# Performance work log

Measured on AMD Instinct MI355X. Metric: run time of the kernel, lower is better.

Reference implementation:

```python
"""Hybrid decoder layer: parallel gated token-mixer branches followed by a convolutional gated MLP.

Sub-layer 1 (token mixing): pre-RMSNorm + adaLN shift/scale from the conditioning vector c. A single
combined input projection yields the columns of every head group: MLA (compressed query latent,
compressed KV latent, shared decoupled rotary key), differential attention (q, k, v), and the
per-channel branch-gate logits. Each branch is projected back to D_MODEL, the branches are merged
by per-channel sigmoid gates, one output projection follows, then an adaLN gated residual add.
Sub-layer 2 (channel mixing): pre-RMSNorm + adaLN, gated MLP with a causal depthwise convolution
(width 3) over positions between the up-projection and the SiLU gate, adaLN gated residual add.

Inputs:  x (BATCH, SEQ, D_MODEL) f32, c (BATCH, D_MODEL) f32, positions (BATCH, SEQ) int32,
         per-layer parameters stacked on a leading DEPTH axis.
Output:  (BATCH, SEQ, D_MODEL).
"""
import math
import jax, jax.numpy as jnp
from jax import lax
import numpy as np

D_MODEL = 2048
BATCH = 4
SEQ = 4096
DEPTH = 1

ROPE_THETA = 10000.0
NORM_EPS = 1e-6
Q_BLOCK = 128
NEG_INF = -1e30

MLA_HEADS = 8
MLA_NOPE_DIM = 128
MLA_ROPE_DIM = 64
MLA_QK_DIM = MLA_NOPE_DIM + MLA_ROPE_DIM
MLA_V_DIM = 128
MLA_Q_RANK = 512
MLA_KV_RANK = 256

DIFF_HEADS = 8
DIFF_HEAD_DIM = 64
DIFF_V_DIM = 2 * DIFF_HEAD_DIM

D_FF = 5632
CONV_WIDTH = 3

N_BRANCHES = 2
IN_SPLITS = (
    MLA_Q_RANK,
    MLA_KV_RANK,
    MLA_ROPE_DIM,
    DIFF_HEADS * 2 * DIFF_HEAD_DIM,
    DIFF_HEADS * 2 * DIFF_HEAD_DIM,
    DIFF_HEADS * DIFF_V_DIM,
    N_BRANCHES * D_MODEL,
)
IN_WIDTH = sum(IN_SPLITS)
MIX_WIDTH_MLA = MLA_HEADS * MLA_V_DIM
MIX_WIDTH_DIFF = DIFF_HEADS * DIFF_V_DIM


def rms_norm(x, g):
    xf = x.astype(jnp.float32)
    y = xf * lax.rsqrt(jnp.mean(xf * xf, axis=-1, keepdims=True) + NORM_EPS)
    return (y * g.astype(jnp.float32)).astype(x.dtype)


def rope(x, positions):
    d = x.shape[-1]
    inv_freq = ROPE_THETA ** (-jnp.arange(0, d, 2, dtype=jnp.float32) / d)
    ang = positions.astype(jnp.float32)[..., None] * inv_freq
    cos = jnp.cos(ang)[:, :, None, :]
    sin = jnp.sin(ang)[:, :, None, :]
    xf = x.astype(jnp.float32)
    x1, x2 = xf[..., : d // 2], xf[..., d // 2:]
    return jnp.concatenate([x1 * cos - x2 * sin, x2 * cos + x1 * sin], axis=-1).astype(x.dtype)


def _causal_mask(i, seq):
    q_idx = i * Q_BLOCK + jnp.arange(Q_BLOCK)
    return (q_idx[:, None] >= jnp.arange(seq)[None, :])[None, None]


def _unblock(o):
    nb, b, q, h, dv = o.shape
    return jnp.moveaxis(o, 0, 1).reshape(b, nb * q, h, dv)


def causal_softmax_attention(q, k, v):
    seq = q.shape[1]
    scale = q.shape[-1] ** -0.5

    def one_block(i):
        qi = lax.dynamic_slice_in_dim(q, i * Q_BLOCK, Q_BLOCK, axis=1)
        s = jnp.einsum('bqhd,bkhd->bhqk', qi, k).astype(jnp.float32) * scale
        p = jax.nn.softmax(jnp.where(_causal_mask(i, seq), s, NEG_INF), axis=-1)
        return jnp.einsum('bhqk,bkhd->bqhd', p.astype(v.dtype), v)

    return _unblock(lax.map(one_block, jnp.arange(seq // Q_BLOCK)))


def causal_differential_attention(q1, q2, k1, k2, v, lam):
    seq = q1.shape[1]
    scale = q1.shape[-1] ** -0.5

    def one_block(i):
        mask = _causal_mask(i, seq)
        q1i = lax.dynamic_slice_in_dim(q1, i * Q_BLOCK, Q_BLOCK, axis=1)
        q2i = lax.dynamic_slice_in_dim(q2, i * Q_BLOCK, Q_BLOCK, axis=1)
        s1 = jnp.einsum('bqhd,bkhd->bhqk', q1i, k1).astype(jnp.float32) * scale
        s2 = jnp.einsum('bqhd,bkhd->bhqk', q2i, k2).astype(jnp.float32) * scale
        p1 = jax.nn.softmax(jnp.where(mask, s1, NEG_INF), axis=-1)
        p2 = jax.nn.softmax(jnp.where(mask, s2, NEG_INF), axis=-1)
        w = p1 - lam * p2
        return jnp.einsum('bhqk,bkhd->bqhd', w.astype(v.dtype), v)

    return _unblock(lax.map(one_block, jnp.arange(seq // Q_BLOCK)))


def causal_depthwise_conv(u, w, b):
    k = w.shape[0]
    seq = u.shape[1]
    up = jnp.pad(u, ((0, 0), (k - 1, 0), (0, 0)))
    return b + sum(up[:, j:j + seq, :] * w[j] for j in range(k))


def hybrid_layer(layer, x, c, positions, w_ada, b_ada, g_norm1, w_in, b_gate, g_q_lat, w_q_up,
                 g_kv_lat, w_kv_up, g_q_mla, g_k_mla, w_o_mla, g_q_diff, g_k_diff, lam_q1, lam_k1,
                 lam_q2, lam_k2, g_sub_diff, w_o_diff, w_out, g_norm2, w_up, conv_w, conv_b, w_down):
    b_, s_, _ = x.shape
    lambda_init = 0.8 - 0.6 * math.exp(-0.3 * layer)

    mod = jnp.einsum('bd,de->be', jax.nn.silu(c), w_ada) + b_ada
    shift1, scale1, gate1, shift2, scale2, gate2 = jnp.split(mod[:, None, :], 6, axis=-1)

    h = rms_norm(x, g_norm1) * (1.0 + scale1) + shift1
    proj = jnp.einsum('bsd,de->bse', h, w_in)
    offsets = [int(o) for o in np.cumsum(IN_SPLITS)[:-1]]
    q_lat, kv_lat, k_pe, dq, dk, dv, gate_logits = jnp.split(proj, offsets, axis=-1)

    q = jnp.einsum('bsr,re->bse', rms_norm(q_lat, g_q_lat), w_q_up)
    q = q.reshape(b_, s_, MLA_HEADS, MLA_QK_DIM)
    kv = jnp.einsum('bsr,re->bse', rms_norm(kv_lat, g_kv_lat), w_kv_up)
    kv = kv.reshape(b_, s_, MLA_HEADS, MLA_NOPE_DIM + MLA_V_DIM)
    k_nope, v_mla = kv[..., :MLA_NOPE_DIM], kv[..., MLA_NOPE_DIM:]
    q_nope = rms_norm(q[..., :MLA_NOPE_DIM], g_q_mla[:MLA_NOPE_DIM])
    q_pe = rope(rms_norm(q[..., MLA_NOPE_DIM:], g_q_mla[MLA_NOPE_DIM:]), positions)
    k_nope = rms_norm(k_nope, g_k_mla[:MLA_NOPE_DIM])
    k_pe = rope(rms_norm(k_pe[:, :, None, :], g_k_mla[MLA_NOPE_DIM:]), positions)
    k_pe = jnp.broadcast_to(k_pe, (b_, s_, MLA_HEADS, MLA_ROPE_DIM))
    q_mla = jnp.concatenate([q_nope, q_pe], axis=-1)
    k_mla = jnp.concatenate([k_nope, k_pe], axis=-1)
    o_mla = causal_softmax_attention(q_mla, k_mla, v_mla).reshape(b_, s_, MIX_WIDTH_MLA)
    o_mla = jnp.einsum('bse,ed->bsd', o_mla, w_o_mla)

    dq = rope(rms_norm(dq.reshape(b_, s_, 2 * DIFF_HEADS, DIFF_HEAD_DIM), g_q_diff), positions)
    dk = rope(rms_norm(dk.reshape(b_, s_, 2 * DIFF_HEADS, DIFF_HEAD_DIM), g_k_diff), positions)
    dq = dq.reshape(b_, s_, DIFF_HEADS, 2, DIFF_HEAD_DIM)
    dk = dk.reshape(b_, s_, DIFF_HEADS, 2, DIFF_HEAD_DIM)
    dv = dv.reshape(b_, s_, DIFF_HEADS, DIFF_V_DIM)
    f32 = jnp.float32
    lam = (jnp.exp(jnp.sum(lam_q1.astype(f32) * lam_k1.astype(f32)))
           - jnp.exp(jnp.sum(lam_q2.astype(f32) * lam_k2.astype(f32))) + lambda_init)
    o_diff = causal_differential_attention(dq[..., 0, :], dq[..., 1, :], dk[..., 0, :], dk[..., 1, :], dv, lam)
    o_diff = rms_norm(o_diff, g_sub_diff) * (1.0 - lambda_init)
    o_diff = jnp.einsum('bse,ed->bsd', o_diff.reshape(b_, s_, MIX_WIDTH_DIFF), w_o_diff)

    g_a, g_b = jnp.split(jax.nn.sigmoid(gate_logits + b_gate), N_BRANCHES, axis=-1)
    mixed = g_a * o_mla + g_b * o_diff
    x = x + gate1 * jnp.einsum('bsd,de->bse', mixed, w_out)

    h2 = rms_norm(x, g_norm2) * (1.0 + scale2) + shift2
    u = jnp.einsum('bsd,df->bsf', h2, w_up)
    u = causal_depthwise_conv(u, conv_w, conv_b)
    val, gte = jnp.split(u, 2, axis=-1)
    y = jnp.einsum('bsf,fd->bsd', jax.nn.silu(gte) * val, w_down)
    return x + gate2 * y


def setup_inputs(seed: int = 0) -> dict:
    key = jax.random.key(seed)
    ks = iter(jax.random.split(key, 40))

    def w(shape, fan_in, gain=1.0):
        return jax.random.normal(next(ks), (DEPTH,) + shape, jnp.float32) * (gain * fan_in ** -0.5)

    def gain(n):
        return 1.0 + 0.02 * jax.random.normal(next(ks), (DEPTH, n), jnp.float32)

    def bias(shape, s=0.02):
        return s * jax.random.normal(next(ks), (DEPTH,) + shape, jnp.float32)

    x = jax.random.normal(next(ks), (BATCH, SEQ, D_MODEL), jnp.float32)
    c = jax.random.normal(next(ks), (BATCH, D_MODEL), jnp.float32)
    offset = jax.random.randint(next(ks), (BATCH, 1), 0, 1024, dtype=jnp.int32)
    positions = (jnp.arange(SEQ, dtype=jnp.int32)[None, :] + offset).astype(jnp.int32)
    return {
        "x": x,
        "c": c,
        "positions": positions,
        "w_ada": w((D_MODEL, 6 * D_MODEL), D_MODEL, 0.5),
        "b_ada": bias((6 * D_MODEL,)),
        "g_norm1": gain(D_MODEL),
        "w_in": w((D_MODEL, IN_WIDTH), D_MODEL),
        "b_gate": bias((N_BRANCHES * D_MODEL,)),
        "g_q_lat": gain(MLA_Q_RANK),
        "w_q_up": w((MLA_Q_RANK, MLA_HEADS * MLA_QK_DIM), MLA_Q_RANK),
        "g_kv_lat": gain(MLA_KV_RANK),
        "w_kv_up": w((MLA_KV_RANK, MLA_HEADS * (MLA_NOPE_DIM + MLA_V_DIM)), MLA_KV_RANK),
        "g_q_mla": gain(MLA_QK_DIM),
        "g_k_mla": gain(MLA_QK_DIM),
        "w_o_mla": w((MIX_WIDTH_MLA, D_MODEL), MIX_WIDTH_MLA),
        "g_q_diff": gain(DIFF_HEAD_DIM),
        "g_k_diff": gain(DIFF_HEAD_DIM),
        "lam_q1": bias((DIFF_HEAD_DIM,), 0.1),
        "lam_k1": bias((DIFF_HEAD_DIM,), 0.1),
        "lam_q2": bias((DIFF_HEAD_DIM,), 0.1),
        "lam_k2": bias((DIFF_HEAD_DIM,), 0.1),
        "g_sub_diff": gain(DIFF_V_DIM),
        "w_o_diff": w((MIX_WIDTH_DIFF, D_MODEL), MIX_WIDTH_DIFF),
        "w_out": w((D_MODEL, D_MODEL), D_MODEL),
        "g_norm2": gain(D_MODEL),
        "w_up": w((D_MODEL, 2 * D_FF), D_MODEL),
        "conv_w": w((CONV_WIDTH, 2 * D_FF), CONV_WIDTH),
        "conv_b": bias((2 * D_FF,)),
        "w_down": w((D_FF, D_MODEL), D_FF),
    }


def reference(x, c, positions, w_ada, b_ada, g_norm1, w_in, b_gate, g_q_lat, w_q_up, g_kv_lat,
              w_kv_up, g_q_mla, g_k_mla, w_o_mla, g_q_diff, g_k_diff, lam_q1, lam_k1, lam_q2, lam_k2,
              g_sub_diff, w_o_diff, w_out, g_norm2, w_up, conv_w, conv_b, w_down):
    for l in range(DEPTH):
        x = hybrid_layer(l, x, c, positions, w_ada[l], b_ada[l], g_norm1[l], w_in[l], b_gate[l],
                         g_q_lat[l], w_q_up[l], g_kv_lat[l], w_kv_up[l], g_q_mla[l], g_k_mla[l],
                         w_o_mla[l], g_q_diff[l], g_k_diff[l], lam_q1[l], lam_k1[l], lam_q2[l],
                         lam_k2[l], g_sub_diff[l], w_o_diff[l], w_out[l], g_norm2[l], w_up[l],
                         conv_w[l], conv_b[l], w_down[l])
    return x
```

## Files before the change

kernel.hip:

```cpp
#include <hip/hip_runtime.h>
#include <hip/hip_cooperative_groups.h>
#include <cstdio>
#include <cstdint>
namespace cg = cooperative_groups;

#define LAS __attribute__((address_space(3)))
typedef unsigned short bf16_t;
typedef short bf16x8 __attribute__((ext_vector_type(8)));
typedef float f32x4 __attribute__((ext_vector_type(4)));
typedef float f32x16 __attribute__((ext_vector_type(16)));
typedef unsigned u32x4 __attribute__((ext_vector_type(4)));
typedef unsigned u32x2 __attribute__((ext_vector_type(2)));

constexpr int NB = 4, SEQ = 4096, DM = 2048, MT = NB * SEQ;
constexpr int DFF = 5632, NUP = 2 * DFF;
constexpr int R_KVL = 512, R_KPE = 768, R_DQ = 832, R_DK = 1856, R_DV = 2880, R_END = 3904;
constexpr int RP = 4096;
constexpr float EPS = 1e-6f;
constexpr float LOG2E = 1.4426950408889634f;
constexpr float QS_MLA = 0.07216878364870322f * LOG2E;
constexpr float QS_DIFF = 0.125f * LOG2E;
constexpr float LAMBDA_INIT = 0.2f;

constexpr size_t MiB = 1u << 20;
// ... 36 lines not shown
__device__ __forceinline__ float rope_invf(int i) { return __builtin_amdgcn_exp2f(-(float)i * (13.287712379549449f / 32.0f)); }
__device__ __forceinline__ void rope_cs2(float posf, float invf, float& cs, float& sn) {
    const float ang = posf * invf;
    const float n = rintf(ang * 0.15915494309189535f);
    float r = fmaf(-n, 6.2831854820251465f, ang);
    r = fmaf(-n, -1.7484555e-7f, r);
    const float rev = r * 0.15915494309189535f;
    cs = __builtin_amdgcn_cosf(rev); sn = __builtin_amdgcn_sinf(rev);
}
#define EPI_LDS_BAR() do { asm volatile("s_waitcnt lgkmcnt(0)" ::: "memory"); __builtin_amdgcn_s_barrier(); asm volatile("" ::: "memory"); } while (0)

namespace pg8 {
constexpr int BM = 256, BK = 64, HALF = 128, HTB = HALF * BK * 2, STAGE_BYTES = 8 * HTB, NXCD = 8, WGM = 8;
__host__ __device__ __forceinline__ int lds_byte(int r, int c) { const int st = (r >> 4) * 2 + (c >> 5), rr = r & 15, cc = c & 31, ob = rr * 64 + cc * 2; return st * 1024 + (ob ^ (((ob >> 9) & 1) << 5)); }
__host__ __device__ __forceinline__ void stage_rc(int b, int& R, int& C) { const int st = b / 1024, sb = b % 1024, swz = sb ^ (((sb >> 9) & 1) << 5); R = (st >> 1) * 16 + swz / 64; C = (st & 1) * 32 + (swz % 64) / 2; }
__host__ __device__ __forceinline__ int perm32(int rho) { const int n = rho >> 4, i = rho & 15; return 8 * (i >> 2) + 4 * n + (i & 3); }

struct Unit { int pm, pn; };
struct Gemm { const bf16_t* A; const bf16_t* Bt; int M, N, K, lda, ldb; };

struct StaticOrder {
    int nM, nN, nwg, G, c;
    __device__ void init(int M, int N, int G_, int c_) { nM = M / BM; nN = N / BM; nwg = nM * nN; G = G_; c = c_; }
    __device__ bool next(int i, Unit& u) const {
        const long L = (long)i * G + c; if (L >= nwg) return false;
        int wgid = (int)L; { const int q = nwg / NXCD, r = nwg % NXCD, xcd = wgid % NXCD, off = wgid / NXCD; wgid = (xcd < r ? xcd * (q + 1) : r * (q + 1) + (xcd - r) * q) + off; }
        const int nig = WGM * nN, gid = wgid / nig, fm = gid * WGM, gsz = (nM - fm) < WGM ? (nM - fm) : WGM;
        u.pm = fm + ((wgid % nig) % gsz); u.pn = (wgid % nig) / gsz; return true;
    }
};


struct EpiProj {
    bf16_t* G; bf16_t* DV; bf16_t* RAWQ; bf16_t* RAWKV; float* SSQ; bf16_t* DQ; bf16_t* DK; bf16_t* KPE;
    const float* bgate; const float* gqd; const float* gkd; const float* gkm; const int* pos;
    __device__ __forceinline__ void operator()(const f32x4 (&acc)[2][2][4][2], const Unit& u, int wr, int wc, int fr, int fq) const {
        const int row0 = u.pm * BM + wr * 64 + fr; const int pn = u.pn;
        if (pn < 23) {
            const bool gate = pn < 16;
            bf16_t* const p0 = G; bf16_t* const p1 = DV; bf16_t* const p2 = RAWQ; bf16_t* const p3 = RAWKV;
            bf16_t* base = pn < 16 ? p0 : (pn < 20 ? p1 : (pn < 22 ? p2 : p3));
            const int colt = pn < 16 ? pn * BM : (pn < 20 ? (pn - 16) * BM : (pn < 22 ? (pn - 20) * BM : 0));
            const int psh = pn < 16 ? 12 : (pn < 20 ? 10 : (pn < 22 ? 9 : 8));
            const int col0 = colt + wc * 32 + 8 * fq;
            f32x4 bv[2][2];
#pragma unroll
            for (int bj = 0; bj < 2; ++bj)
#pragma unroll
                for (int n = 0; n < 2; ++n) bv[bj][n] = gate ? *(const f32x4*)(bgate + col0 + bj * HALF + 4 * n) : (f32x4){0.f, 0.f, 0.f, 0.f};
#pragma unroll
            for (int ai = 0; ai < 2; ++ai)
#pragma unroll
                for (int m = 0; m < 4; ++m) { const int row = row0 + ai * HALF + m * 16; bf16_t* rowp = base + ((size_t)row << psh) + col0; float ss = 0.f;
#pragma unroll
                    for (int bj = 0; bj < 2; ++bj) { f32x4 v0 = acc[ai][bj][m][0] + bv[bj][0], v1 = acc[ai][bj][m][1] + bv[bj][1];
                        if (gate) {
#pragma unroll
                            for (int j = 0; j < 4; ++j) { v0[j] = sigmoidf_fast(v0[j]); v1[j] = sigmoidf_fast(v1[j]); } }
                        ss += (v0[0] * v0[0] + v0[1] * v0[1]) + (v0[2] * v0[2] + v0[3] * v0[3]) + (v1[0] * v1[0] + v1[1] * v1[1]) + (v1[2] * v1[2] + v1[3] * v1[3]);
                        u32x4 w; w.x = pk_bf16(v0[0], v0[1]); w.y = pk_bf16(v0[2], v0[3]); w.z = pk_bf16(v1[0], v1[1]); w.w = pk_bf16(v1[2], v1[3]);
                        *(u32x4*)(rowp + bj * HALF) = w; }
                    if (pn >= 20) { ss += __shfl_xor(ss, 16); ss += __shfl_xor(ss, 32); if (fq == 0) SSQ[(size_t)row * 12 + (pn - 20) * 4 + wc] = ss; } }
        } else {
            const bool isq = pn < 27, iskpe = pn == 31;
            if (iskpe && wc != 0) return;
            const float* const ga = gqd; const float* const gb = gkd; const float* const gc = gkm + 128;
            const float* gp = isq ? ga : (iskpe ? gc : gb);
            bf16_t* const o0 = DQ; bf16_t* const o1 = DK; bf16_t* const o2 = KPE;
            bf16_t* ob = isq ? o0 : (iskpe ? o2 : o1);
            const int osh = iskpe ? 6 : 10, grp = iskpe ? 0 : 4 * (pn - (isq ? 23 : 27)) + wc;
            const float qs = isq ? QS_DIFF : 1.0f;
            f32x4 g0[2], g1[2]; float invf[2][4];
// ... 125 lines not shown
                    bf16_t* op = VM + (size_t)row * 1024 + 128 * h + 64 * gg + 8 * fq;
                    *(u32x4*)op = pack8(lo); *(u32x4*)(op + 32) = pack8(hi8);
                    asm volatile("" ::: "memory"); }
        }
    }
};
#undef EPI_SS16
#undef EPI_RQ
struct EpiPlain {
    bf16_t* O; int ldc;
    __device__ __forceinline__ void operator()(const f32x4 (&acc)[2][2][4][2], const Unit& u, int wr, int wc, int fr, int fq) const {
        const int row0 = u.pm * BM + wr * 64 + fr; const int col0 = u.pn * BM + wc * 32 + 8 * fq;
#pragma unroll
        for (int ai = 0; ai < 2; ++ai)
#pragma unroll
            for (int m = 0; m < 4; ++m) { bf16_t* rowp = O + (size_t)(row0 + ai * HALF + m * 16) * ldc + col0;
#pragma unroll
                for (int bj = 0; bj < 2; ++bj) { const f32x4 v0 = acc[ai][bj][m][0], v1 = acc[ai][bj][m][1];
                    u32x4 w; w.x = pk_bf16(v0[0], v0[1]); w.y = pk_bf16(v0[2], v0[3]); w.z = pk_bf16(v1[0], v1[1]); w.w = pk_bf16(v1[2], v1[3]);
                    *(u32x4*)(rowp + bj * HALF) = w; } }
    }
};
template <bool ADD> struct EpiGate {
    bf16_t* O; const bf16_t* Tin; const bf16_t* Gt; int gcol;
    __device__ __forceinline__ void operator()(const f32x4 (&acc)[2][2][4][2], const Unit& u, int wr, int wc, int fr, int fq) const {
        const int row0 = u.pm * BM + wr * 64 + fr; const int col0 = u.pn * BM + wc * 32 + 8 * fq;
#pragma unroll
        for (int ai = 0; ai < 2; ++ai)
#pragma unroll
            for (int m = 0; m < 4; ++m) { const size_t row = (size_t)(row0 + ai * HALF + m * 16);
#pragma unroll
                for (int bj = 0; bj < 2; ++bj) { const f32x4 v0 = acc[ai][bj][m][0], v1 = acc[ai][bj][m][1];
                    const int col = col0 + bj * HALF;
                    const u32x4 gr = *(const u32x4*)(Gt + row * RP + gcol + col); float g[8]; unpack8(gr, g);
                    float o[8];
#pragma unroll
                    for (int j = 0; j < 4; ++j) { o[j] = g[j] * v0[j]; o[4 + j] = g[4 + j] * v1[j]; }
                    if (ADD) { const u32x4 tr = *(const u32x4*)(Tin + row * DM + col); float t[8]; unpack8(tr, t);
#pragma unroll
                        for (int j = 0; j < 8; ++j) o[j] += t[j]; }
                    *(u32x4*)(O + row * DM + col) = pack8(o); } }
    }
};
struct RatioHook {
    const bf16_t* Gt;
    __device__ __forceinline__ void operator()(f32x4 (&acc)[2][2][4][2], const Unit& u, int wr, int wc, int fr, int fq) const {
        const int row0 = u.pm * BM + wr * 64 + fr; const int col0 = u.pn * BM + wc * 32 + 8 * fq;
#pragma unroll
        for (int ai = 0; ai < 2; ++ai)
#pragma unroll
            for (int m = 0; m < 4; ++m) { const bf16_t* gp = Gt + (size_t)(row0 + ai * HALF + m * 16) * RP + col0;
#pragma unroll
                for (int bj = 0; bj < 2; ++bj) {
                    const u32x4 ar = *(const u32x4*)(gp + bj * HALF), br = *(const u32x4*)(gp + 2048 + bj * HALF);
                    float a[8], b[8]; unpack8(ar, a); unpack8(br, b);
#pragma unroll
                    for (int j = 0; j < 4; ++j) { acc[ai][bj][m][0][j] *= a[j] * __builtin_amdgcn_rcpf(b[j]); acc[ai][bj][m][1][j] *= a[4 + j] * __builtin_amdgcn_rcpf(b[4 + j]); }
                    asm volatile("" : "+v"(acc[ai][bj][m][0]), "+v"(acc[ai][bj][m][1]) :: "memory"); __builtin_amdgcn_sched_barrier(0);
                } }
    }
};
struct EpiRes1 {
    const float* base; bf16_t* out; const float* gatev;
    __device__ __forceinline__ void operator()(const f32x4 (&acc)[2][2][4][2], const Unit& u, int wr, int wc, int fr, int fq) const {
        const int row0 = u.pm * BM + wr * 64 + fr; const int col0 = u.pn * BM + wc * 32 + 8 * fq;
        const float* gp = gatev + (size_t)(u.pm >> 4) * (6 * DM);
        f32x4 gv[2][2];
#pragma unroll
        for (int bj = 0; bj < 2; ++bj)
#pragma unroll
            for (int n = 0; n < 2; ++n) gv[bj][n] = *(const f32x4*)(gp + col0 + bj * HALF + 4 * n);
#pragma unroll
        for (int ai = 0; ai < 2; ++ai)
#pragma unroll
            for (int m = 0; m < 4; ++m) { const size_t off = (size_t)(row0 + ai * HALF + m * 16) * DM + col0;
#pragma unroll
                for (int bj = 0; bj < 2; ++bj) { const f32x4 b0 = *(const f32x4*)(base + off + bj * HALF), b1 = *(const f32x4*)(base + off + bj * HALF + 4);
                    const f32x4 v0 = b0 + gv[bj][0] * acc[ai][bj][m][0], v1 = b1 + gv[bj][1] * acc[ai][bj][m][1];
                    u32x4 w; w.x = pk_bf16(v0[0], v0[1]); w.y = pk_bf16(v0[2], v0[3]); w.z = pk_bf16(v1[0], v1[1]); w.w = pk_bf16(v1[2], v1[3]);
                    *(u32x4*)(out + off + bj * HALF) = w; } }
    }
};
struct EpiRes2 {
    const bf16_t* base; float* out; const float* gatev;
    __device__ __forceinline__ void operator()(const f32x4 (&acc)[2][2][4][2], const Unit& u, int wr, int wc, int fr, int fq) const {
        const int row0 = u.pm * BM + wr * 64 + fr; const int col0 = u.pn * BM + wc * 32 + 8 * fq;
        const float* gp = gatev + (size_t)(u.pm >> 4) * (6 * DM);
        f32x4 gv[2][2];
#pragma unroll
        for (int bj = 0; bj < 2; ++bj)
#pragma unroll
            for (int n = 0; n < 2; ++n) gv[bj][n] = *(const f32x4*)(gp + col0 + bj * HALF + 4 * n);
#pragma unroll
        for (int ai = 0; ai < 2; ++ai)
#pragma unroll
            for (int m = 0; m < 4; ++m) { const size_t off = (size_t)(row0 + ai * HALF + m * 16) * DM + col0;
#pragma unroll
                for (int bj = 0; bj < 2; ++bj) { const u32x4 br = *(const u32x4*)(base + off + bj * HALF); float bs[8]; unpack8(br, bs);
                    *(f32x4*)(out + off + bj * HALF) = (f32x4){bs[0], bs[1], bs[2], bs[3]} + gv[bj][0] * acc[ai][bj][m][0];
                    *(f32x4*)(out + off + bj * HALF + 4) = (f32x4){bs[4], bs[5], bs[6], bs[7]} + gv[bj][1] * acc[ai][bj][m][1]; } }
    }
};
__device__ __forceinline__ float dpp_shift1(float cur, float prev) {
    const int t = __builtin_amdgcn_update_dpp(0, __float_as_int(prev), 0x121, 0xf, 0xf, false);
    return __int_as_float(__builtin_amdgcn_update_dpp(t, __float_as_int(cur), 0x111, 0xf, 0xf, false));
}
__device__ __forceinline__ float dpp_shift2(float cur, float prev) {
    const int t = __builtin_amdgcn_update_dpp(0, __float_as_int(prev), 0x122, 0xf, 0xf, false);
    return __int_as_float(__builtin_amdgcn_update_dpp(t, __float_as_int(cur), 0x112, 0xf, 0xf, false));
}
struct EpiConv {
    bf16_t* ACT; bf16_t* SIDE; const float* cw; const float* cb;
    __device__ __forceinline__ void operator()(const f32x4 (&acc)[2][2][4][2], const Unit& u, int wr, int wc, int fr, int fq) const {
#pragma unroll
        for (int n = 0; n < 2; ++n) {
            const int ch = u.pn * 128 + wc * 32 + 8 * fq + 4 * n;
            const f32x4 w0v = *(const f32x4*)(cw + ch), w1v = *(const f32x4*)(cw + NUP + ch), w2v = *(const f32x4*)(cw + 2 * NUP + ch), bv = *(const f32x4*)(cb + ch);
            const f32x4 w0g = *(const f32x4*)(cw + DFF + ch), w1g = *(const f32x4*)(cw + NUP + DFF + ch), w2g = *(const f32x4*)(cw + 2 * NUP + DFF + ch), bg = *(const f32x4*)(cb + DFF + ch);
#pragma unroll
            for (int ai = 0; ai < 2; ++ai) {
                const int seg = u.pm * 4 + ai * 2 + wr;
#pragma unroll
                for (int m = 0; m < 4; ++m) {
                    const f32x4 uv = acc[ai][0][m][n], ug = acc[ai][1][m][n];
                    const f32x4 pv = m ? acc[ai][0][m ? m - 1 : 0][n] : (f32x4){0.f, 0.f, 0.f, 0.f};
                    const f32x4 pg = m ? acc[ai][1][m ? m - 1 : 0][n] : (f32x4){0.f, 0.f, 0.f, 0.f};
                    f32x4 a;
#pragma unroll
                    for (int j = 0; j < 4; ++j) {
                        const float s1v = dpp_shift1(uv[j], pv[j]), s2v = dpp_shift2(uv[j], pv[j]);
                        const float s1g = dpp_shift1(ug[j], pg[j]), s2g = dpp_shift2(ug[j], pg[j]);
                        const float yv = bv[j] + w2v[j] * uv[j] + w1v[j] * s1v + w0v[j] * s2v;
                        const float yg = bg[j] + w2g[j] * ug[j] + w1g[j] * s1g + w0g[j] * s2g;
                        a[j] = yv * yg * sigmoidf_fast(yg);
                    }
                    const size_t row = (size_t)seg * 64 + m * 16 + fr;
                    if (m > 0 || fr >= 2) { u32x2 w; w.x = pk_bf16(a[0], a[1]); w.y = pk_bf16(a[2], a[3]); *(u32x2*)(ACT + row * DFF + ch) = w; }
                    if ((m == 0 && fr < 2) || (m == 3 && fr >= 14)) { bf16_t* sp = SIDE + ((size_t)seg * 4 + (m == 0 ? fr : fr - 12)) * NUP + ch;
                        u32x2 sv, sg; sv.x = pk_bf16(uv[0], uv[1]); sv.y = pk_bf16(uv[2], uv[3]); sg.x = pk_bf16(ug[0], ug[1]); sg.y = pk_bf16(ug[2], ug[3]);
                        *(u32x2*)sp = sv; *(u32x2*)(sp + DFF) = sg; }
                }
            }
        }
    }
};

struct NoHook { __device__ __forceinline__ void operator()(f32x4 (&)[2][2][4][2], const Unit&, int, int, int, int) const {} };
template <class Epi, bool HOOK = false, class Hook = NoHook>
__device__ __forceinline__ void gemm_phase(LAS unsigned char* lds, const Gemm g, const StaticOrder& S, const Epi& E, const Hook& Hk = Hook()) {
    const int tid = threadIdx.x, wid = __builtin_amdgcn_readfirstlane(tid >> 6), lane = tid & 63, wr = wid >> 2, wc = wid & 3, fr = lane & 15, fq = lane >> 4;
    const int K = g.K, nt = K / BK, lda = g.lda, ldb = g.ldb ? g.ldb : g.K;
    const size_t halfoff = (size_t)K * 2;
    unsigned voffA[2], voffB[2];
#pragma unroll
    for (int i = 0; i < 2; ++i) { int R, C; stage_rc(tid * 16 + i * 8192, R, C); const int Rb = (R & ~31) + perm32(R & 31);
        voffA[i] = (unsigned)(R * lda + C) * 2u; voffB[i] = (unsigned)(Rb * ldb + C) * 2u; }
    const size_t kstep = (size_t)(BK * 2);
    const size_t hstepA = (size_t)HALF * lda * 2, hstepB = (size_t)HALF * ldb * 2;
    const size_t tstepA = 2 * hstepA, tstepB = 2 * hstepB;
    const unsigned ldsw = (unsigned)wid * 1024u;
    const int aoff = lds_byte(wr * 64 + fr, fq * 8), boff = lds_byte(wc * 32 + fr, fq * 8);
#define PG8_SA(b, h) (((b) * 2 + (h)) * HTB)
#define PG8_SB(b, h) ((4 + (b) * 2 + (h)) * HTB)
#define PG8_STAGE(bufoff, gbase, voff) do { _Pragma("unroll") for (int _i = 0; _i < 2; ++_i) \
        __builtin_amdgcn_global_load_lds((const unsigned*)((const char*)(gbase) + (voff)[_i]), (LAS unsigned*)(lds + (bufoff) + ldsw + _i * 8192), 16, 0, 0); } while (0)
#define PG8_LDA(dst, b, h) do { _Pragma("unroll") for (int m = 0; m < 4; ++m) _Pragma("unroll") for (int k = 0; k < 2; ++k) dst[m][k] = *(const LAS bf16x8*)(lds + PG8_SA(b, h) + aoff + m * 2048 + k * 1024); } while (0)
#define PG8_LDB(dst, b, h) do { _Pragma("unroll") for (int n = 0; n < 2; ++n) _Pragma("unroll") for (int k = 0; k < 2; ++k) dst[n][k] = *(const LAS bf16x8*)(lds + PG8_SB(b, h) + boff + n * 2048 + k * 1024); } while (0)
#define PG8_MMA(ai, bj, At, Bt) do { __builtin_amdgcn_s_setprio(1); _Pragma("unroll") for (int m = 0; m < 4; ++m) _Pragma("unroll") for (int n = 0; n < 2; ++n) _Pragma("unroll") for (int k = 0; k < 2; ++k) \
        acc[ai][bj][m][n] = __builtin_amdgcn_mfma_f32_16x16x32_bf16(Bt[n][k], At[m][k], acc[ai][bj][m][n], 0, 0, 0); __builtin_amdgcn_s_setprio(0); } while (0)
#define PG8_WAIT_V(n) asm volatile("s_waitcnt vmcnt(" #n ")" ::: "memory")
#define PG8_WAIT_L(n) asm volatile("s_waitcnt lgkmcnt(" #n ")" ::: "memory")
#define PG8_BAR __builtin_amdgcn_s_barrier()
#define PG8_SCHED __builtin_amdgcn_sched_barrier(0)
// ... 206 lines not shown
struct Args { const void* in[29]; float* out; unsigned char* ws; int ph_lo, ph_hi; };

struct Frame {
    LAS unsigned char* lds; int tid, lane, wave, G, gw, NGW;

};

__device__ __forceinline__ void transpose_item(const float* W, int Kp, int N, bf16_t* WT, int k0, int n0, int dst_row0, int hi_extra, const float* kgain, LAS float* scr, int lane) {
    const float* wp = W + (size_t)(k0 + (lane >> 4)) * N + n0 + 4 * (lane & 15);
    f32x4 v[16];
#pragma unroll
    for (int i = 0; i < 16; ++i) v[i] = *(const f32x4*)(wp + (size_t)(4 * i) * N);
    if (kgain) {
#pragma unroll
        for (int i = 0; i < 16; ++i) v[i] = v[i] * kgain[k0 + 4 * i + (lane >> 4)]; }
#pragma unroll
    for (int i = 0; i < 16; ++i) { LAS float* d = scr + (4 * i + (lane >> 4)) * 65 + 4 * (lane & 15); d[0] = v[i].x; d[1] = v[i].y; d[2] = v[i].z; d[3] = v[i].w; }
    asm volatile("s_waitcnt lgkmcnt(0)" ::: "memory");
    const int c = lane >> 3;
#pragma unroll
    for (int j = 0; j < 8; ++j) { const int n = (lane & 7) + 8 * j; const LAS float* s = scr + (8 * c) * 65 + n;
        u32x4 o; o.x = pk_bf16(s[0 * 65], s[1 * 65]); o.y = pk_bf16(s[2 * 65], s[3 * 65]); o.z = pk_bf16(s[4 * 65], s[5 * 65]); o.w = pk_bf16(s[6 * 65], s[7 * 65]);
        *(u32x4*)(WT + (size_t)(dst_row0 + n + (n >= 32 ? hi_extra : 0)) * Kp + k0 + 8 * c) = o; }
    asm volatile("s_waitcnt lgkmcnt(0)" ::: "memory");
}
__device__ __forceinline__ void transpose_weight(const Frame& F, const float* W, int K, int N, bf16_t* WT, int mode, int Kp = 0, const float* kgain = nullptr) {
    if (Kp == 0) Kp = K;
    LAS float* scr = (LAS float*)(F.lds + F.wave * 16640);
    const int nblk = N / 64, nitems = (K / 64) * nblk;
    for (int it = F.gw; it < nitems; it += F.NGW) {
        const int kb = it / nblk, nb = it % nblk, n0 = 64 * nb; int dst = n0;
        int hx = 0;
        if (mode == 1) {
            if (n0 >= R_END) dst = n0 - R_END;
            else if (n0 >= R_DV) dst = 4096 + (n0 - R_DV);
            else if (n0 < R_KPE) dst = 5120 + n0;
            else if (n0 < R_DQ) { dst = 256 * 31; hx = 96; }
            else { const int g = (n0 - R_DQ) >> 6; dst = 256 * (23 + (g >> 2)) + 32 * (g & 3); hx = 96; }
        }
        if (mode == 2) { const int isg = n0 >= DFF, c = n0 - isg * DFF; dst = 256 * (c >> 7) + 128 * isg + (c & 127); }
        if (mode == 3) { const int h = n0 / 192, blk = (n0 % 192) >> 6, hb = h >> 2, hq = h & 3;
            dst = blk < 2 ? 256 * (3 * hb + (hq >> 1)) + 32 * (2 * (hq & 1) + blk) : 256 * (3 * hb + 2) + 32 * hq; hx = 96; }
        if (mode == 4) { dst = 256 * (n0 >> 8) + 32 * ((n0 & 255) >> 6); hx = 96; }
        transpose_item(W, Kp, N, WT, 64 * kb, n0, dst, hx, kgain, scr, F.lane);
    }
}
__device__ __forceinline__ void modnorm_rows(const Frame& F, const float* X, const float* g, const float* shift, const float* scale, bf16_t* out) {
    for (int m = F.gw; m < MT; m += F.NGW) {
        const int b = m >> 12;
        const f32x4* xr = (const f32x4*)(X + (size_t)m * DM) + F.lane;
        f32x4 v[8]; float s = 0.f;
#pragma unroll
        for (int j = 0; j < 8; ++j) { v[j] = xr[64 * j]; s += (v[j].x * v[j].x + v[j].y * v[j].y) + (v[j].z * v[j].z + v[j].w * v[j].w); }
        const float rs = 1.0f / sqrtf(wave_sum(s) * (1.0f / DM) + EPS);
        u32x2* o8 = (u32x2*)(out + (size_t)m * DM) + F.lane;
#pragma unroll
        for (int j = 0; j < 8; ++j) { const int col = 256 * j + 4 * F.lane;
            const f32x4 gg = *(const f32x4*)(g + col), sc = *(const f32x4*)(scale + (size_t)b * 6 * DM + col), sh = *(const f32x4*)(shift + (size_t)b * 6 * DM + col);
            const f32x4 y = v[j] * rs * gg * (sc + 1.0f) + sh;
            u32x2 wv; wv.x = pk_bf16(y.x, y.y); wv.y = pk_bf16(y.z, y.w); o8[64 * j] = wv; }
    }
}
__device__ __forceinline__ void modnorm_rows_bf16(const Frame& F, const bf16_t* X, const float* g, const float* shift, const float* scale, bf16_t* out) {
    for (int m = F.gw; m < MT; m += F.NGW) {
        const int b = m >> 12;
        const u32x4* xr = (const u32x4*)(X + (size_t)m * DM) + F.lane;
        float v[4][8]; float s = 0.f;
// ... 119 lines not shown
#define P_g_q_diff ((const float*)args.in[15])
#define P_g_k_diff ((const float*)args.in[16])
#define P_lam_q1 ((const float*)args.in[17])
#define P_lam_k1 ((const float*)args.in[18])
#define P_lam_q2 ((const float*)args.in[19])
#define P_lam_k2 ((const float*)args.in[20])
#define P_g_sub ((const float*)args.in[21])
#define P_w_o_diff ((const float*)args.in[22])
#define P_w_out ((const float*)args.in[23])
#define P_g_norm2 ((const float*)args.in[24])
#define P_w_up ((const float*)args.in[25])
#define P_conv_w ((const float*)args.in[26])
#define P_conv_b ((const float*)args.in[27])
#define P_w_down ((const float*)args.in[28])
#define P_out (args.out)
#define P_ctl ((unsigned*)(args.ws + WS_CTL))
#define P_mod ((float*)(args.ws + WS_MOD))
#define P_part ((float*)(args.ws + WS_PART))
#define P_KPE ((bf16_t*)(args.ws + WS_KPE))
#define P_WB1 ((bf16_t*)(args.ws + WS_WB1))
#define P_WQ ((bf16_t*)(args.ws + WS_WQ))
#define P_WKV ((bf16_t*)(args.ws + WS_WKV))
#define P_WOM ((bf16_t*)(args.ws + WS_WOM))
#define P_WOUT ((bf16_t*)(args.ws + WS_WOUT))
#define P_Hb ((bf16_t*)(args.ws + WS_H))
#define P_DQ ((bf16_t*)(args.ws + WS_DQ))
#define P_DK ((bf16_t*)(args.ws + WS_DK))
#define P_MIX ((bf16_t*)(args.ws + WS_MIX))
#define P_Gb ((bf16_t*)(args.ws + WS_G))
#define P_WUP ((bf16_t*)(args.ws + WS_WUP))
#define P_WDN ((bf16_t*)(args.ws + WS_WDN))
#define P_O2 ((bf16_t*)(args.ws + WS_O2))
#define P_ACT ((bf16_t*)(args.ws + WS_ACT))
#define P_SIDE ((bf16_t*)(args.ws + WS_SIDE))
#define P_X1B ((bf16_t*)(args.ws + WS_X1B))
#define P_DV ((bf16_t*)(args.ws + WS_DV))
#define P_QM ((bf16_t*)(args.ws + WS_QM))
#define P_KN ((bf16_t*)(args.ws + WS_KN))
#define P_RAWQ ((bf16_t*)(args.ws + WS_RAWQ))
#define P_RAWKV ((bf16_t*)(args.ws + WS_RAWKV))
#define P_SSQ ((float*)(args.ws + WS_SSQ))
#define P_VM ((bf16_t*)(args.ws + WS_VM))
__global__ void __launch_bounds__(NTHREADS, 2) fwd_kernel(Args args) {
    extern __shared__ __attribute__((aligned(16))) unsigned char lds_raw[];
    cg::grid_group grid = cg::this_grid();
    Frame F;
    F.lds = (LAS unsigned char*)lds_raw; F.tid = threadIdx.x; F.lane = F.tid & 63; F.wave = __builtin_amdgcn_readfirstlane(F.tid >> 6);
    F.G = gridDim.x; F.gw = blockIdx.x * NWAVES + F.wave; F.NGW = F.G * NWAVES;
    volatile LAS int* misc = (volatile LAS int*)(F.lds + MISC_OFF);
    if (F.tid < 32) misc[F.tid] = 0;
    __syncthreads();
    const XcdBarrier bar = xcd_barrier_post(P_ctl + CW_BAR, (volatile LAS unsigned*)(misc + 8));
    if (args.ph_lo < 0) grid.sync();

    const int lo = args.ph_lo, hi_ = args.ph_hi;
#ifndef PHASE_MASK
#define PHASE_MASK 0x7fff
#endif
#define IN(k) (((PHASE_MASK >> (k)) & 1) && lo <= (k) && (k) < hi_)
#define SEAM(k) do { if (IN(k) && IN((k) + 1)) xcd_barrier(bar); } while (0)
#ifndef REP_MASK
#define REP_MASK 0
#endif
#define REPS(k) ((((REP_MASK) >> (k)) & 1) ? 2 : 1)
#define PHASE(k) if (IN(k)) for (int rep = 0; rep < REPS(k); ++rep, (rep < REPS(k) ? xcd_barrier(bar) : (void)0))

    PHASE(0) {
// ... 2 lines not shown
            float a0 = 0.f, a1 = 0.f, a2 = 0.f, a3 = 0.f;
#pragma unroll 1
            for (int dq = 0; dq < 4; ++dq) {
                float sl[4];
#pragma unroll
                for (int b = 0; b < 4; ++b) { const float cv = P_cvec[b * DM + d0 + 64 * dq + F.lane]; sl[b] = cv * sigmoidf_fast(cv); }
#pragma unroll 16
                for (int dd = 0; dd < 64; ++dd) {
                    const float wv = P_w_ada[(size_t)(d0 + 64 * dq + dd) * (6 * DM) + e];
                    a0 += wv * __shfl(sl[0], dd); a1 += wv * __shfl(sl[1], dd); a2 += wv * __shfl(sl[2], dd); a3 += wv * __shfl(sl[3], dd);
                }
            }
            LAS float* red = (LAS float*)(F.lds + 133120);
            __syncthreads();
            red[(F.wave * 4 + 0) * 64 + F.lane] = a0; red[(F.wave * 4 + 1) * 64 + F.lane] = a1; red[(F.wave * 4 + 2) * 64 + F.lane] = a2; red[(F.wave * 4 + 3) * 64 + F.lane] = a3;
            __syncthreads();
            if (F.wave < 4) { float sacc = P_b_ada[e];
#pragma unroll
                for (int w8 = 0; w8 < 8; ++w8) sacc += red[(w8 * 4 + F.wave) * 64 + F.lane];
                P_mod[F.wave * (6 * DM) + e] = sacc; }
        }
        transpose_weight(F, P_w_in, DM, 8000, P_WB1, 1);
        transpose_weight(F, P_w_q_up, 512, 1536, P_WQ, 3, 0, P_g_q_lat);
        transpose_weight(F, P_w_kv_up, 256, 2048, P_WKV, 4, 0, P_g_kv_lat);
        transpose_weight(F, P_w_o_mla, 1024, DM, P_WOM, 0, 2048);
        transpose_weight(F, P_w_o_diff, 1024, DM, P_WOM + 1024, 0, 2048);
        transpose_weight(F, P_w_out, DM, DM, P_WOUT, 0);
    }
    SEAM(0);
    PHASE(2) modnorm_rows(F, P_x, P_g_norm1, P_mod + 0 * DM, P_mod + 1 * DM, P_Hb);
    SEAM(2);
    PHASE(3) {
        pg8::Gemm g{P_Hb, P_WB1, MT, 8192, DM, DM, 0}; pg8::StaticOrder S; S.init(MT, 8192, F.G, (int)blockIdx.x);
        pg8::EpiProj E{P_Gb, P_DV, P_RAWQ, P_RAWKV, P_SSQ, P_DQ, P_DK, P_KPE, P_b_gate, P_g_q_diff, P_g_k_diff, P_g_k_mla, P_pos};
        pg8::gemm_phase(F.lds, g, S, E);
    }
    SEAM(3);
    PHASE(5) {
        LAS float* xch = (LAS float*)(F.lds + 133120);
        { pg8::Gemm g{P_RAWQ, P_WQ, MT, 1536, 512, 512, 0}; pg8::StaticOrder S; S.init(MT, 1536, F.G, (int)blockIdx.x); pg8::EpiQ E{P_QM, P_SSQ, P_g_q_mla, P_pos, xch}; pg8::gemm_phase(F.lds, g, S, E); }
        { pg8::Gemm g{P_RAWKV, P_WKV, MT, 2048, 256, 256, 0}; pg8::StaticOrder S; S.init(MT, 2048, F.G, (int)blockIdx.x); pg8::EpiKV E{P_KN, P_VM, P_SSQ, P_g_k_mla, xch}; pg8::gemm_phase(F.lds, g, S, E); }
    }
    SEAM(5);
    PHASE(7) {
        float lam;
        { const float a = wave_sum(P_lam_q1[F.lane] * P_lam_k1[F.lane]), b = wave_sum(P_lam_q2[F.lane] * P_lam_k2[F.lane]); lam = expf(a) - expf(b) + LAMBDA_INIT; }
        const int lane = F.lane, r32 = lane & 31, hi = lane >> 5, w = F.wave;
        for (;;) {
            if (F.tid == 0) misc[0] = (int)__hip_atomic_fetch_add(P_ctl, 1u, __ATOMIC_RELAXED, __HIP_MEMORY_SCOPE_AGENT);
            __syncthreads();
            const int uidx = misc[0] - rep * (1024 + F.G);
            __syncthreads();
            if (uidx >= 1024) break;
            const int qb = 15 - (uidx >> 6), within = uidx & 63, kind = within >> 5, bh = within & 31, b = bh >> 3, h = bh & 7;
            const int q0 = 256 * qb; const size_t row0 = (size_t)b * SEQ; const size_t mrow = row0 + q0 + 32 * w + r32;
            f32x16 o[4]; float l;
            if (kind == 1) {
                att::attn_tiles<192>(P_QM + row0 * 1536 + 192 * h, 1536, P_KN + row0 * 1024 + 128 * h, 1024, P_KPE + row0 * 64, P_VM + row0 * 1024 + 128 * h, 1024, q0, F.lds, o, l);
                const float inv = 1.0f / l;
#pragma unroll
                for (int db = 0; db < 4; ++db)
#pragma unroll
                    for (int g = 0; g < 4; ++g) { u32x2 wv; wv.x = pk_bf16(o[db][4 * g] * inv, o[db][4 * g + 1] * inv); wv.y = pk_bf16(o[db][4 * g + 2] * inv, o[db][4 * g + 3] * inv);
                        *(u32x2*)(P_O2 + mrow * DM + 128 * h + 32 * db + 8 * g + 4 * hi) = wv; }
            } else {
                const bf16_t* Vt = P_DV + row0 * 1024 + 128 * h;
                att::attn_tiles<64>(P_DQ + row0 * 1024 + 128 * h, 1024, P_DK + row0 * 1024 + 128 * h, 1024, nullptr, Vt, 1024, q0, F.lds, o, l);
                LAS unsigned* stash = (LAS unsigned*)(F.lds + att::Cfg<64>::TOTAL) + F.tid;
                { const float inv = 1.0f / l;
#pragma unroll
                  for (int db = 0; db < 4; ++db)
#pragma unroll
                      for (int g = 0; g < 4; ++g) { stash[(db * 8 + g * 2) * 512] = pk_bf16(o[db][4 * g] * inv, o[db][4 * g + 1] * inv); stash[(db * 8 + g * 2 + 1) * 512] = pk_bf16(o[db][4 * g + 2] * inv, o[db][4 * g + 3] * inv); } }
                att::attn_tiles<64>(P_DQ + row0 * 1024 + 128 * h + 64, 1024, P_DK + row0 * 1024 + 128 * h + 64, 1024, nullptr, Vt, 1024, q0, F.lds, o, l);
                const float inv2 = lam / l; float ss = 0.f;
#pragma unroll
                for (int db = 0; db < 4; ++db)
#pragma unroll
                    for (int g = 0; g < 4; ++g) {
                        const unsigned sx = stash[(db * 8 + g * 2) * 512], sy = stash[(db * 8 + g * 2 + 1) * 512];
                        const float d0 = bf_lo(sx) - inv2 * o[db][4 * g], d1 = bf_hi(sx) - inv2 * o[db][4 * g + 1];
                        const float d2 = bf_lo(sy) - inv2 * o[db][4 * g + 2], d3 = bf_hi(sy) - inv2 * o[db][4 * g + 3];
                        o[db][4 * g] = d0; o[db][4 * g + 1] = d1; o[db][4 * g + 2] = d2; o[db][4 * g + 3] = d3; ss += (d0 * d0 + d1 * d1) + (d2 * d2 + d3 * d3); }
                ss += __shfl_xor(ss, 32);
                const float rs = (1.0f - LAMBDA_INIT) / sqrtf(ss * (1.0f / 128.0f) + EPS);
#pragma unroll
                for (int db = 0; db < 4; ++db)
#pragma unroll
                    for (int g = 0; g < 4; ++g) { const int dv = 32 * db + 8 * g + 4 * hi; const f32x4 gs = *(const f32x4*)(P_g_sub + dv);
                        u32x2 wv; wv.x = pk_bf16(o[db][4 * g] * rs * gs.x, o[db][4 * g + 1] * rs * gs.y); wv.y = pk_bf16(o[db][4 * g + 2] * rs * gs.z, o[db][4 * g + 3] * rs * gs.w);
                        *(u32x2*)(P_O2 + mrow * DM + 1024 + 128 * h + dv) = wv; }
            }
        }
    }
    SEAM(7);
    PHASE(8) { pg8::Gemm g{P_O2, P_WOM, MT, DM, 1024, 2048, 2048}; pg8::StaticOrder S; S.init(MT, DM, F.G, (int)blockIdx.x); pg8::EpiGate<false> E{P_MIX, nullptr, P_Gb, 2048}; pg8::RatioHook Hk{P_Gb};
        pg8::gemm_phase<pg8::EpiGate<false>, true, pg8::RatioHook>(F.lds, g, S, E, Hk); }
    SEAM(8);
    PHASE(10) { pg8::Gemm g{P_MIX, P_WOUT, MT, DM, DM, DM, 0}; pg8::StaticOrder S; S.init(MT, DM, F.G, (int)blockIdx.x); pg8::EpiRes1 E{P_x, P_X1B, P_mod + 2 * DM}; pg8::gemm_phase(F.lds, g, S, E); }
    SEAM(10);
    PHASE(11) {
        modnorm_rows_bf16(F, P_X1B, P_g_norm2, P_mod + 3 * DM, P_mod + 4 * DM, P_Hb);
        transpose_weight(F, P_w_up, DM, NUP, P_WUP, 2);
        transpose_weight(F, P_w_down, DFF, DM, P_WDN, 0);
    }
    SEAM(11);
    PHASE(12) { pg8::Gemm g{P_Hb, P_WUP, MT, NUP, DM, DM, 0}; pg8::StaticOrder S; S.init(MT, NUP, F.G, (int)blockIdx.x); pg8::EpiConv E{P_ACT, P_SIDE, P_conv_w, P_conv_b}; pg8::gemm_phase(F.lds, g, S, E); }
    SEAM(12);
    PHASE(13) {
        for (int i = blockIdx.x * NTHREADS + F.tid; i < 256 * 2 * (DFF / 4); i += F.G * NTHREADS) {
            const int c = (i % (DFF / 4)) * 4, j = (i / (DFF / 4)) & 1, seg = i / (2 * (DFF / 4));
            const bool hasprev = (seg & 63) != 0;
            const bf16_t* sp = P_SIDE + (size_t)seg * 4 * NUP; const bf16_t* pp = P_SIDE + (size_t)(seg - 1) * 4 * NUP;
#define LD4B(p) ({ const u32x2 r_ = *(const u32x2*)(p); (f32x4){bf_lo(r_.x), bf_hi(r_.x), bf_lo(r_.y), bf_hi(r_.y)}; })
            const f32x4 z = (f32x4){0.f, 0.f, 0.f, 0.f};
            f32x4 a;
            f32x4 y[2];
#pragma unroll
            for (int hlf = 0; hlf < 2; ++hlf) {
                const int cc = c + hlf * DFF;
                const f32x4 ut = LD4B(sp + (size_t)j * NUP + cc);
                const f32x4 u1 = j ? LD4B(sp + cc) : (hasprev ? LD4B(pp + (size_t)3 * NUP + cc) : z);
                const f32x4 u2 = hasprev ? LD4B(pp + (size_t)(j ? 3 : 2) * NUP + cc) : z;
                const f32x4 w0 = *(const f32x4*)(P_conv_w + cc), w1 = *(const f32x4*)(P_conv_w + NUP + cc), w2 = *(const f32x4*)(P_conv_w + 2 * NUP + cc), bb = *(const f32x4*)(P_conv_b + cc);
                y[hlf] = bb + w2 * ut + w1 * u1 + w0 * u2;
            }
#pragma unroll
            for (int q = 0; q < 4; ++q) a[q] = y[0][q] * y[1][q] * sigmoidf_fast(y[1][q]);
            u32x2 wv; wv.x = pk_bf16(a[0], a[1]); wv.y = pk_bf16(a[2], a[3]);
            *(u32x2*)(P_ACT + ((size_t)seg * 64 + j) * DFF + c) = wv;
        }
    }
    SEAM(13);
    PHASE(14) { pg8::Gemm g{P_ACT, P_WDN, MT, DM, DFF, DFF, 0}; pg8::StaticOrder S; S.init(MT, DM, F.G, (int)blockIdx.x); pg8::EpiRes2 E{P_X1B, P_out, P_mod + 5 * DM}; pg8::gemm_phase(F.lds, g, S, E); }
#undef IN
#undef SEAM
}

#undef P_x
#undef P_cvec
#undef P_pos
#undef P_w_ada
#undef P_b_ada
#undef P_g_norm1
#undef P_w_in
#undef P_b_gate
#undef P_g_q_lat
#undef P_w_q_up
#undef P_g_kv_lat
#undef P_w_kv_up
#undef P_g_q_mla
#undef P_g_k_mla
#undef P_w_o_mla
#undef P_g_q_diff
#undef P_g_k_diff
#undef P_lam_q1
// ... 77 lines not shown
```

Baseline: 2.431 ms.

## Precompute branch gate ratio in projection epilogue and store conv halo in fp32

The gate columns of the input projection are reordered so each tile holds matching channels of both branch gates. The epilogue then computes the sigmoid ratio and the second gate directly and stores them as two dense 2048-wide arrays instead of a 4096-wide raw-logit layout. The later output-projection hook and gate epilogue read one precomputed value instead of two plus a reciprocal, which cuts gate reads in phase 8. The conv halo side buffer also moves from bf16 to fp32, which removes rounding of boundary rows at the cost of twice the side-buffer traffic.

After: 2.398 ms (median of 2 runs). Within noise of the previous version (-1.4%).

```diff
diff --git a/kernel.hip b/kernel.hip
--- a/kernel.hip
+++ b/kernel.hip
@@ -92,12 +92,29 @@
 
 
 struct EpiProj {
-    bf16_t* G; bf16_t* DV; bf16_t* RAWQ; bf16_t* RAWKV; float* SSQ; bf16_t* DQ; bf16_t* DK; bf16_t* KPE;
+    bf16_t* G;
     const float* bgate; const float* gqd; const float* gkd; const float* gkm; const int* pos;
     __device__ __forceinline__ void operator()(const f32x4 (&acc)[2][2][4][2], const Unit& u, int wr, int wc, int fr, int fq) const {
         const int row0 = u.pm * BM + wr * 64 + fr; const int pn = u.pn;
-        if (pn < 23) {
-            const bool gate = pn < 16;
+        unsigned char* const wsb = (unsigned char*)G - WS_G;
+        bf16_t* const DV = (bf16_t*)(wsb + WS_DV); bf16_t* const RAWQ = (bf16_t*)(wsb + WS_RAWQ); bf16_t* const RAWKV = (bf16_t*)(wsb + WS_RAWKV); float* const SSQ = (float*)(wsb + WS_SSQ);
+        bf16_t* const DQ = (bf16_t*)(wsb + WS_DQ); bf16_t* const DK = (bf16_t*)(wsb + WS_DK); bf16_t* const KPE = (bf16_t*)(wsb + WS_KPE);
+        if (pn < 16) {
+            const int ch0 = pn * 128 + wc * 32 + 8 * fq;
+            bf16_t* const gr_ = G;
+#pragma unroll
+            for (int ai = 0; ai < 2; ++ai)
+#pragma unroll
+                for (int m = 0; m < 4; ++m) { const size_t off = (size_t)(row0 + ai * HALF + m * 16) * 2048 + ch0; float rr[8], gg[8];
+#pragma unroll
+                    for (int n = 0; n < 2; ++n) { const f32x4 ba = *(const f32x4*)(bgate + ch0 + 4 * n), bb = *(const f32x4*)(bgate + 2048 + ch0 + 4 * n);
+#pragma unroll
+                        for (int j = 0; j < 4; ++j) { const float ea = __builtin_amdgcn_exp2f(-(acc[ai][0][m][n][j] + ba[j]) * LOG2E), eb = __builtin_amdgcn_exp2f(-(acc[ai][1][m][n][j] + bb[j]) * LOG2E);
+                            gg[4 * n + j] = __builtin_amdgcn_rcpf(1.0f + eb); rr[4 * n + j] = (1.0f + eb) * __builtin_amdgcn_rcpf(1.0f + ea); } }
+                    *(u32x4*)(gr_ + off) = pack8(rr); *(u32x4*)(gr_ + (size_t)MT * 2048 + off) = pack8(gg);
+                    asm volatile("" ::: "memory"); }
+        } else if (pn < 23) {
+            const bool gate = false;
             bf16_t* const p0 = G; bf16_t* const p1 = DV; bf16_t* const p2 = RAWQ; bf16_t* const p3 = RAWKV;
             bf16_t* base = pn < 16 ? p0 : (pn < 20 ? p1 : (pn < 22 ? p2 : p3));
             const int colt = pn < 16 ? pn * BM : (pn < 20 ? (pn - 16) * BM : (pn < 22 ? (pn - 20) * BM : 0));
@@ -289,7 +306,7 @@
 #pragma unroll
                 for (int bj = 0; bj < 2; ++bj) { const f32x4 v0 = acc[ai][bj][m][0], v1 = acc[ai][bj][m][1];
                     const int col = col0 + bj * HALF;
-                    const u32x4 gr = *(const u32x4*)(Gt + row * RP + gcol + col); float g[8]; unpack8(gr, g);
+                    const u32x4 gr = *(const u32x4*)(Gt + row * DM + gcol + col); float g[8]; unpack8(gr, g);
                     float o[8];
 #pragma unroll
                     for (int j = 0; j < 4; ++j) { o[j] = g[j] * v0[j]; o[4 + j] = g[4 + j] * v1[j]; }
@@ -306,13 +323,13 @@
 #pragma unroll
         for (int ai = 0; ai < 2; ++ai)
 #pragma unroll
-            for (int m = 0; m < 4; ++m) { const bf16_t* gp = Gt + (size_t)(row0 + ai * HALF + m * 16) * RP + col0;
+            for (int m = 0; m < 4; ++m) { const bf16_t* gp = Gt + (size_t)(row0 + ai * HALF + m * 16) * 2048 + col0;
 #pragma unroll
                 for (int bj = 0; bj < 2; ++bj) {
-                    const u32x4 ar = *(const u32x4*)(gp + bj * HALF), br = *(const u32x4*)(gp + 2048 + bj * HALF);
-                    float a[8], b[8]; unpack8(ar, a); unpack8(br, b);
-#pragma unroll
-                    for (int j = 0; j < 4; ++j) { acc[ai][bj][m][0][j] *= a[j] * __builtin_amdgcn_rcpf(b[j]); acc[ai][bj][m][1][j] *= a[4 + j] * __builtin_amdgcn_rcpf(b[4 + j]); }
+                    const u32x4 ar = *(const u32x4*)(gp + bj * HALF);
+                    float a[8]; unpack8(ar, a);
+#pragma unroll
+                    for (int j = 0; j < 4; ++j) { acc[ai][bj][m][0][j] *= a[j]; acc[ai][bj][m][1][j] *= a[4 + j]; }
                     asm volatile("" : "+v"(acc[ai][bj][m][0]), "+v"(acc[ai][bj][m][1]) :: "memory"); __builtin_amdgcn_sched_barrier(0);
                 } }
     }
@@ -367,7 +384,7 @@
     return __int_as_float(__builtin_amdgcn_update_dpp(t, __float_as_int(cur), 0x112, 0xf, 0xf, false));
 }
 struct EpiConv {
-    bf16_t* ACT; bf16_t* SIDE; const float* cw; const float* cb;
+    bf16_t* ACT; float* SIDE; const float* cw; const float* cb;
     __device__ __forceinline__ void operator()(const f32x4 (&acc)[2][2][4][2], const Unit& u, int wr, int wc, int fr, int fq) const {
 #pragma unroll
         for (int n = 0; n < 2; ++n) {
@@ -393,9 +410,8 @@
                     }
                     const size_t row = (size_t)seg * 64 + m * 16 + fr;
                     if (m > 0 || fr >= 2) { u32x2 w; w.x = pk_bf16(a[0], a[1]); w.y = pk_bf16(a[2], a[3]); *(u32x2*)(ACT + row * DFF + ch) = w; }
-                    if ((m == 0 && fr < 2) || (m == 3 && fr >= 14)) { bf16_t* sp = SIDE + ((size_t)seg * 4 + (m == 0 ? fr : fr - 12)) * NUP + ch;
-                        u32x2 sv, sg; sv.x = pk_bf16(uv[0], uv[1]); sv.y = pk_bf16(uv[2], uv[3]); sg.x = pk_bf16(ug[0], ug[1]); sg.y = pk_bf16(ug[2], ug[3]);
-                        *(u32x2*)sp = sv; *(u32x2*)(sp + DFF) = sg; }
+                    if (m == 0 && fr < 2) { float* sp = SIDE + ((size_t)seg * 4 + fr) * NUP + ch; *(f32x4*)sp = uv; *(f32x4*)(sp + DFF) = ug; }
+                    if (m == 3 && fr >= 14) { float* sp = SIDE + ((size_t)seg * 4 + 2 + (fr - 14)) * NUP + ch; *(f32x4*)sp = uv; *(f32x4*)(sp + DFF) = ug; }
                 }
             }
         }
@@ -668,7 +684,7 @@
         const int kb = it / nblk, nb = it % nblk, n0 = 64 * nb; int dst = n0;
         int hx = 0;
         if (mode == 1) {
-            if (n0 >= R_END) dst = n0 - R_END;
+            if (n0 >= R_END) { const int gc = n0 - R_END, isb = gc >= 2048, c = gc - isb * 2048; dst = 256 * (c >> 7) + 128 * isb + (c & 127); }
             else if (n0 >= R_DV) dst = 4096 + (n0 - R_DV);
             else if (n0 < R_KPE) dst = 5120 + n0;
             else if (n0 < R_DQ) { dst = 256 * 31; hx = 96; }
@@ -854,7 +870,7 @@
 #define P_WDN ((bf16_t*)(args.ws + WS_WDN))
 #define P_O2 ((bf16_t*)(args.ws + WS_O2))
 #define P_ACT ((bf16_t*)(args.ws + WS_ACT))
-#define P_SIDE ((bf16_t*)(args.ws + WS_SIDE))
+#define P_SIDE ((float*)(args.ws + WS_SIDE))
 #define P_X1B ((bf16_t*)(args.ws + WS_X1B))
 #define P_DV ((bf16_t*)(args.ws + WS_DV))
 #define P_QM ((bf16_t*)(args.ws + WS_QM))
@@ -923,7 +939,7 @@
     SEAM(2);
     PHASE(3) {
         pg8::Gemm g{P_Hb, P_WB1, MT, 8192, DM, DM, 0}; pg8::StaticOrder S; S.init(MT, 8192, F.G, (int)blockIdx.x);
-        pg8::EpiProj E{P_Gb, P_DV, P_RAWQ, P_RAWKV, P_SSQ, P_DQ, P_DK, P_KPE, P_b_gate, P_g_q_diff, P_g_k_diff, P_g_k_mla, P_pos};
+        pg8::EpiProj E{P_Gb, P_b_gate, P_g_q_diff, P_g_k_diff, P_g_k_mla, P_pos};
         pg8::gemm_phase(F.lds, g, S, E);
     }
     SEAM(3);
@@ -985,7 +1001,7 @@
         }
     }
     SEAM(7);
-    PHASE(8) { pg8::Gemm g{P_O2, P_WOM, MT, DM, 1024, 2048, 2048}; pg8::StaticOrder S; S.init(MT, DM, F.G, (int)blockIdx.x); pg8::EpiGate<false> E{P_MIX, nullptr, P_Gb, 2048}; pg8::RatioHook Hk{P_Gb};
+    PHASE(8) { pg8::Gemm g{P_O2, P_WOM, MT, DM, 1024, 2048, 2048}; pg8::StaticOrder S; S.init(MT, DM, F.G, (int)blockIdx.x); pg8::EpiGate<false> E{P_MIX, nullptr, P_Gb + (size_t)MT * 2048, 0}; pg8::RatioHook Hk{P_Gb};
         pg8::gemm_phase<pg8::EpiGate<false>, true, pg8::RatioHook>(F.lds, g, S, E, Hk); }
     SEAM(8);
     PHASE(10) { pg8::Gemm g{P_MIX, P_WOUT, MT, DM, DM, DM, 0}; pg8::StaticOrder S; S.init(MT, DM, F.G, (int)blockIdx.x); pg8::EpiRes1 E{P_x, P_X1B, P_mod + 2 * DM}; pg8::gemm_phase(F.lds, g, S, E); }
@@ -1002,17 +1018,16 @@
         for (int i = blockIdx.x * NTHREADS + F.tid; i < 256 * 2 * (DFF / 4); i += F.G * NTHREADS) {
             const int c = (i % (DFF / 4)) * 4, j = (i / (DFF / 4)) & 1, seg = i / (2 * (DFF / 4));
             const bool hasprev = (seg & 63) != 0;
-            const bf16_t* sp = P_SIDE + (size_t)seg * 4 * NUP; const bf16_t* pp = P_SIDE + (size_t)(seg - 1) * 4 * NUP;
-#define LD4B(p) ({ const u32x2 r_ = *(const u32x2*)(p); (f32x4){bf_lo(r_.x), bf_hi(r_.x), bf_lo(r_.y), bf_hi(r_.y)}; })
+            const float* sp = P_SIDE + (size_t)seg * 4 * NUP; const float* pp = P_SIDE + (size_t)(seg - 1) * 4 * NUP;
             const f32x4 z = (f32x4){0.f, 0.f, 0.f, 0.f};
             f32x4 a;
             f32x4 y[2];
 #pragma unroll
             for (int hlf = 0; hlf < 2; ++hlf) {
                 const int cc = c + hlf * DFF;
-                const f32x4 ut = LD4B(sp + (size_t)j * NUP + cc);
-                const f32x4 u1 = j ? LD4B(sp + cc) : (hasprev ? LD4B(pp + (size_t)3 * NUP + cc) : z);
-                const f32x4 u2 = hasprev ? LD4B(pp + (size_t)(j ? 3 : 2) * NUP + cc) : z;
+                const f32x4 ut = *(const f32x4*)(sp + (size_t)j * NUP + cc);
+                const f32x4 u1 = j ? *(const f32x4*)(sp + cc) : (hasprev ? *(const f32x4*)(pp + (size_t)3 * NUP + cc) : z);
+                const f32x4 u2 = hasprev ? *(const f32x4*)(pp + (size_t)(j ? 3 : 2) * NUP + cc) : z;
                 const f32x4 w0 = *(const f32x4*)(P_conv_w + cc), w1 = *(const f32x4*)(P_conv_w + NUP + cc), w2 = *(const f32x4*)(P_conv_w + 2 * NUP + cc), bb = *(const f32x4*)(P_conv_b + cc);
                 y[hlf] = bb + w2 * ut + w1 * u1 + w0 * u2;
             }
```
